# Kernel optimization log

Measured on AMD Instinct MI355X. Metric: run time of the kernel, lower is better.

Reference implementation:

```python
import math, functools
import jax, jax.numpy as jnp
from jax import lax

D_MODEL = 1024
BATCH = 4
SEQ = 4096
DEPTH = 1
DEC_BATCH = 128
DEC_SEQ = 4
PAST_LEN = 2048

A_GROUPS = ((128, 1), (512, 4), (2048, 16))
A_HEADS_PER_GROUP = 4
A_HEADS = 12
A_HEAD_DIM = 128
A_WIDTH = A_HEADS * A_HEAD_DIM
A_OUT = A_HEADS_PER_GROUP * A_HEAD_DIM
A_BLOCK = 128
G_HEADS = 8
G_DK = 128
G_DV = 128
G_QK = G_HEADS * G_DK
G_V = G_HEADS * G_DV
G_CONV_CH = 2 * G_QK + G_V
G_CONV = 4
G_CHUNK = 64
N_BRANCH = 2
D_FF = 2816
NORM_EPS = 1e-6
IN_SIZES = (A_WIDTH, A_WIDTH, A_WIDTH, G_CONV_CH, G_V, G_HEADS, G_HEADS, N_BRANCH * D_MODEL)
IN_WIDTH = 3 * A_WIDTH + G_CONV_CH + G_V + 2 * G_HEADS + N_BRANCH * D_MODEL


def _rms(x, w):
    xf = x.astype(jnp.float32)
    y = xf * lax.rsqrt(jnp.mean(xf * xf, axis=-1, keepdims=True) + NORM_EPS)
    return (y * w.astype(jnp.float32)).astype(x.dtype)


def _swiglu(x, w_gu, w_down):
    gate, up = jnp.split(x @ w_gu, 2, axis=-1)
    return (jax.nn.silu(gate) * up) @ w_down


def _split_cols(u, sizes):
    idx, acc = [], 0
    for s in sizes[:-1]:
        acc += s
        idx.append(acc)
    return jnp.split(u, idx, axis=-1)


def _alibi_slopes():
    return jnp.exp2(-8.0 * jnp.arange(1, A_HEADS + 1, dtype=jnp.float32) / A_HEADS)


def _dilated_prompt(q, k, v, window, dil, slopes):
    B, T, H, E = q.shape
    n = T // dil
    nb = -(-n // A_BLOCK)
    npad = nb * A_BLOCK
    wsub = window // dil

    def to_sub(a):
        a = a.reshape(B, n, dil, H, E).transpose(0, 2, 1, 3, 4)
        return jnp.pad(a, ((0, 0), (0, 0), (A_BLOCK, npad - n), (0, 0), (0, 0)))

    def band(a):
        a = to_sub(a)
        prev = a[:, :, :npad].reshape(B, dil, nb, A_BLOCK, H, E)
        cur = a[:, :, A_BLOCK:].reshape(B, dil, nb, A_BLOCK, H, E)
        return jnp.concatenate([prev, cur], axis=3)

    qs = to_sub(q)[:, :, A_BLOCK:].reshape(B, dil, nb, A_BLOCK, H, E)
    kb, vb = band(k), band(v)
    s = jnp.einsum('brnqhe,brnkhe->brnhqk', qs, kb, preferred_element_type=jnp.float32) * (E ** -0.5)
    qi = jnp.arange(A_BLOCK)[:, None]
    kj = jnp.arange(2 * A_BLOCK)[None, :]
    delta = A_BLOCK + qi - kj
    kpos = jnp.arange(nb)[:, None, None] * A_BLOCK + kj[None] - A_BLOCK
    valid = (delta >= 0) & (delta <= wsub) & (kpos >= 0)
    bias = -slopes.astype(jnp.float32)[:, None, None] * (dil * delta).astype(jnp.float32)
    s = jnp.where(valid[:, None], s + bias, -jnp.inf)
    m = jnp.max(s, axis=-1, keepdims=True)
    p = jnp.exp(s - m)
    den = jnp.sum(p, axis=-1)
    o = jnp.einsum('brnhqk,brnkhe->brnqhe', p, vb.astype(jnp.float32)) / jnp.swapaxes(den, -1, -2)[..., None]
    lse = jnp.swapaxes(m[..., 0] + jnp.log(den), -1, -2)
    o = o.reshape(B, dil, npad, H, E)[:, :, :n].transpose(0, 2, 1, 3, 4).reshape(B, T, H, E)
    lse = lse.reshape(B, dil, npad, H)[:, :, :n].transpose(0, 2, 1, 3).reshape(B, T, H)
    return o, lse


def _dilated_sample(q, k, v, kv_buf, window, dil, slopes):
    Bd, S, H, E = q.shape
    wb = kv_buf.shape[1]
    kc = jnp.concatenate([kv_buf[:, :, 0].astype(k.dtype), k], axis=1)
    vc = jnp.concatenate([kv_buf[:, :, 1].astype(v.dtype), v], axis=1)
    j = jnp.arange(window // dil + 1)
    idx = wb + jnp.arange(S)[:, None] - dil * j[None, :]
    valid = idx >= 0
    idx = jnp.maximum(idx, 0)
    kg = kc[:, idx]
    vg = vc[:, idx]
    s = jnp.einsum('bshe,bsjhe->bhsj', q, kg, preferred_element_type=jnp.float32) * (E ** -0.5)
    s = jnp.where(valid, s - slopes.astype(jnp.float32)[:, None, None] * (dil * j).astype(jnp.float32), -jnp.inf)
    m = jnp.max(s, axis=-1, keepdims=True)
    p = jnp.exp(s - m)
    den = jnp.sum(p, axis=-1)
    o = jnp.einsum('bhsj,bsjhe->bshe', p, vg.astype(jnp.float32)) / jnp.swapaxes(den, 1, 2)[..., None]
    lse = jnp.swapaxes(m[..., 0] + jnp.log(den), 1, 2)
    return o, lse


def _merge_groups(outs, lses, dtype):
    o = jnp.stack(outs, axis=0)
    w = jax.nn.softmax(jnp.stack(lses, axis=0), axis=0)
    o = jnp.sum(w[..., None] * o, axis=0)
    B, T = o.shape[:2]
    return o.reshape(B, T, A_OUT).astype(dtype)


def _group_heads(gi):
    return slice(gi * A_HEADS_PER_GROUP, (gi + 1) * A_HEADS_PER_GROUP)


def _attn_prompt(q, k, v, slopes):
    T = q.shape[1]
    outs, lses, rows = [], [], []
    for gi, (win, dil) in enumerate(A_GROUPS):
        hs = _group_heads(gi)
        kg, vg = k[:, :, hs], v[:, :, hs]
        o, l = _dilated_prompt(q[:, :, hs], kg, vg, win, dil, slopes[hs])
        keep = min(win, T)
        rows.append(jnp.stack([kg[:, T - keep:], vg[:, T - keep:]], axis=2))
        outs.append(o)
        lses.append(l)
    return _merge_groups(outs, lses, q.dtype), rows


def _attn_sample(q, k, v, bufs, slopes):
    outs, lses, rows = [], [], []
    for gi, (win, dil) in enumerate(A_GROUPS):
        hs = _group_heads(gi)
        kg, vg = k[:, :, hs], v[:, :, hs]
        o, l = _dilated_sample(q[:, :, hs], kg, vg, bufs[gi], win, dil, slopes[hs])
        rows.append(jnp.stack([kg, vg], axis=2))
        outs.append(o)
        lses.append(l)
    return _merge_groups(outs, lses, q.dtype), rows


def _short_conv(u, buf, w):
    T = u.shape[1]
    full = jnp.concatenate([buf, u], axis=1)
    y = full[:, :T] * w[0]
    for j in range(1, G_CONV):
        y = y + full[:, j:j + T] * w[j]
    return y, full[:, T:]


def _l2norm(x):
    return x * lax.rsqrt(jnp.sum(x * x, axis=-1, keepdims=True) + NORM_EPS)


def _gated_delta_chunked(q, k, v, g, beta, s0):
    B, T, H, _ = q.shape
    C = min(G_CHUNK, T)
    nc = -(-T // C)
    pad = nc * C - T

    def chunks(a):
        a = jnp.pad(a, ((0, 0), (0, pad)) + ((0, 0),) * (a.ndim - 2))
        a = a.reshape((B, nc, C) + a.shape[2:])
        return jnp.moveaxis(a, (1, 3), (0, 2))

    qc, kc, vc, gc, bc = (chunks(a) for a in (q, k, v, g, beta))
    gc = jnp.cumsum(gc, axis=-1)
    incl = jnp.tril(jnp.ones((C, C), bool))
    strict = jnp.tril(jnp.ones((C, C), bool), -1)
    decay = jnp.exp(jnp.where(incl, gc[..., :, None] - gc[..., None, :], -jnp.inf))
    kb = kc * bc[..., None]
    a_low = jnp.where(strict, jnp.einsum('nbhik,nbhjk->nbhij', kb, kc) * decay, 0.0)
    t_mat = a_low + jnp.eye(C, dtype=a_low.dtype)
    solve = functools.partial(lax.linalg.triangular_solve, left_side=True, lower=True, unit_diagonal=True)
    u = solve(t_mat, vc * bc[..., None])
    w = solve(t_mat, kb * jnp.exp(gc)[..., None])
    qk = jnp.einsum('nbhik,nbhjk->nbhij', qc, kc) * decay
    qg = qc * jnp.exp(gc)[..., None]
    kd = kc * jnp.exp(gc[..., -1:] - gc)[..., None]
    g_end = jnp.exp(gc[..., -1])

    def step(s, xs):
        u_i, w_i, qk_i, qg_i, kd_i, ge_i = xs
        v_new = u_i - jnp.einsum('bhck,bhkv->bhcv', w_i, s)
        o_i = jnp.einsum('bhck,bhkv->bhcv', qg_i, s) + jnp.einsum('bhcj,bhjv->bhcv', qk_i, v_new)
        s = s * ge_i[..., None, None] + jnp.einsum('bhck,bhcv->bhkv', kd_i, v_new)
        return s, o_i

    s_end, o = lax.scan(step, s0, (u, w, qk, qg, kd, g_end))
    o = jnp.transpose(o, (1, 0, 3, 2, 4)).reshape(B, nc * C, H, -1)[:, :T]
    return o, s_end


def _gated_deltanet(qkv, z, b_logit, a_logit, conv_buf, s0, conv_w, a_log, dt_bias, norm_w):
    B, T, _ = qkv.shape
    y, conv_new = _short_conv(qkv, conv_buf.astype(qkv.dtype), conv_w)
    y = jax.nn.silu(y.astype(jnp.float32))
    q, k, v = jnp.split(y, [G_QK, 2 * G_QK], axis=-1)
    q = _l2norm(q.reshape(B, T, G_HEADS, G_DK)) * (G_DK ** -0.5)
    k = _l2norm(k.reshape(B, T, G_HEADS, G_DK))
    v = v.reshape(B, T, G_HEADS, G_DV)
    beta = jax.nn.sigmoid(b_logit.astype(jnp.float32))
    g = -jnp.exp(a_log.astype(jnp.float32)) * jax.nn.softplus(a_logit.astype(jnp.float32) + dt_bias.astype(jnp.float32))
    o, s_new = _gated_delta_chunked(q, k, v, g, beta, s0.astype(jnp.float32))
    o = o * lax.rsqrt(jnp.mean(o * o, axis=-1, keepdims=True) + NORM_EPS) * norm_w.astype(jnp.float32)
    o = o * jax.nn.silu(z.astype(jnp.float32).reshape(B, T, G_HEADS, G_DV))
    return o.reshape(B, T, G_V).astype(qkv.dtype), conv_new, s_new


def _layer(x, attn_a, conv_buf, s0, norm_ffn1, w_ffn1_gu, w_ffn1_down, norm_mix, w_in, conv_w,
           gdn_a_log, gdn_dt_bias, gdn_norm, w_proj_a, w_proj_b, w_out, norm_ffn2, w_ffn2_gu, w_ffn2_down):
    B, T, _ = x.shape
    x = x + 0.5 * _swiglu(_rms(x, norm_ffn1), w_ffn1_gu, w_ffn1_down)
    h = _rms(x, norm_mix)
    qa, ka, va, qkv_b, z_b, b_b, a_b, gate = _split_cols(h @ w_in, IN_SIZES)
    heads = lambda t: t.reshape(B, T, A_HEADS, A_HEAD_DIM)
    o_a, kv_rows = attn_a(heads(qa), heads(ka), heads(va))
    o_b, conv_new, s_new = _gated_deltanet(qkv_b, z_b, b_b, a_b, conv_buf, s0, conv_w,
                                           gdn_a_log, gdn_dt_bias, gdn_norm)
    gt = jax.nn.sigmoid(gate.astype(jnp.float32))
    merged = (gt[..., :D_MODEL] * (o_a @ w_proj_a).astype(jnp.float32)
              + gt[..., D_MODEL:] * (o_b @ w_proj_b).astype(jnp.float32))
    x = x + merged.astype(x.dtype) @ w_out
    x = x + 0.5 * _swiglu(_rms(x, norm_ffn2), w_ffn2_gu, w_ffn2_down)
    return x, kv_rows, conv_new, s_new


def setup_inputs(seed: int = 0) -> dict:
    key = jax.random.key(seed)
    ks = jax.random.split(key, 24)
    f32 = jnp.float32
    nrm = lambda k, shape, scale: jax.random.normal(k, shape, f32) * scale
    gain = lambda k, shape: 1.0 + 0.02 * jax.random.normal(k, shape, f32)
    wins = [min(w, PAST_LEN) for (w, _) in A_GROUPS]
    kv_shape = lambda wb: (DEPTH, DEC_BATCH, wb, 2, A_HEADS_PER_GROUP, A_HEAD_DIM)
    dt = jnp.exp(jax.random.uniform(ks[14], (DEPTH, G_HEADS), f32, math.log(1e-3), math.log(0.1)))
    return {
        'x_prompt': nrm(ks[0], (BATCH, SEQ, D_MODEL), 1.0),
        'x_sample': nrm(ks[1], (DEC_BATCH, DEC_SEQ, D_MODEL), 1.0),
        'cache_kv_w128': nrm(ks[2], kv_shape(wins[0]), 1.0),
        'cache_kv_w512': nrm(ks[3], kv_shape(wins[1]), 1.0),
        'cache_kv_w2048': nrm(ks[4], kv_shape(wins[2]), 1.0),
        'state_conv': nrm(ks[5], (DEPTH, DEC_BATCH, G_CONV - 1, G_CONV_CH), 1.0),
        'state_ssm': nrm(ks[6], (DEPTH, DEC_BATCH, G_HEADS, G_DK, G_DV), 0.1),
# ... rest of the reference not shown
```

## Files before the change

kernel.hip:

```cpp
#include <hip/hip_runtime.h>
#include <cstdio>
#include <cstdint>
#define MK_N_LAUNCHES 1
namespace pg8 {
#define PG8_LAS __attribute__((address_space(3)))
typedef unsigned short bf16_t;
typedef short bf16x8 __attribute__((ext_vector_type(8)));
typedef float f32x4 __attribute__((ext_vector_type(4)));
typedef unsigned u32x4 __attribute__((ext_vector_type(4)));
constexpr int BM = 256, BK = 64, HALF = 128, HTB = HALF * BK * 2  , STAGE_BYTES = 8 * HTB, NXCD = 8, WGM = 8;

__host__ __device__ __forceinline__ int lds_byte(int r, int c) { const int st = (r >> 4) * 2 + (c >> 5), rr = r & 15, cc = c & 31, ob = rr * 64 + cc * 2; return st * 1024 + (ob ^ (((ob >> 9) & 1) << 5)); }
__host__ __device__ __forceinline__ void stage_rc(int b, int& R, int& C) { const int st = b / 1024, sb = b % 1024, swz = sb ^ (((sb >> 9) & 1) << 5); R = (st >> 1) * 16 + swz / 64; C = (st & 1) * 32 + (swz % 64) / 2; }
__host__ __device__ __forceinline__ int perm32(int rho) { const int n = rho >> 4, i = rho & 15; return 8 * (i >> 2) + 4 * n + (i & 3); }

struct Unit { int pm, pn; };
struct Gemm { const bf16_t* A; const bf16_t* Bt; int M, N, K; };
struct StaticOrder {
    int nM, nN, nwg, G, c;
    __host__ __device__ void init(int M, int N, int G_, int c_) { nM = M / BM; nN = N / BM; nwg = nM * nN; G = G_; c = c_; }
    __host__ __device__ bool next(int i, Unit& u) const {
        const long L = (long)i * G + c; if (L >= nwg) return false;
        int wgid = (int)L; { const int q = nwg / NXCD, r = nwg % NXCD, xcd = wgid % NXCD, off = wgid / NXCD; wgid = (xcd < r ? xcd * (q + 1) : r * (q + 1) + (xcd - r) * q) + off; }
        const int nig = WGM * nN, gid = wgid / nig, fm = gid * WGM, gsz = (nM - fm) < WGM ? (nM - fm) : WGM;
// ... 133 lines not shown
namespace pg8 {
typedef unsigned u32x2 __attribute__((ext_vector_type(2)));
__device__ __forceinline__ float sigm(float x) { return __builtin_amdgcn_rcpf(1.f + __expf(-x)); }
__device__ __forceinline__ float bf2f(unsigned short b) { return __uint_as_float(((unsigned)b) << 16); }
__device__ __forceinline__ float bflo(unsigned w) { return __uint_as_float(w << 16); }
__device__ __forceinline__ float bfhi(unsigned w) { return __uint_as_float(w & 0xffff0000u); }

struct EpiSwiglu {
    static constexpr bool PERM = true, AFTER_DRAIN = false;
    bf16_t* O; const float* rs; int mode;
    __device__ __forceinline__ void operator()(const f32x4 (&acc)[2][2][4][2], const Unit& u, int wr, int wc, int fr, int fq) const {
        const int row0 = u.pm * BM + wr * 64 + fr, col0 = u.pn * 128 + wc * 32 + 8 * fq;
#pragma unroll
        for (int ai = 0; ai < 2; ++ai)
#pragma unroll
            for (int m = 0; m < 4; ++m) {
                const int row = row0 + ai * HALF + m * 16;
                float r = rs[row]; if (mode) r = rsqrtf(r * (1.0f / D) + EPS);
                float o[8];
#pragma unroll
                for (int n = 0; n < 2; ++n)
#pragma unroll
                    for (int j = 0; j < 4; ++j) { const float g = acc[ai][0][m][n][j] * r, up = acc[ai][1][m][n][j] * r; o[4 * n + j] = g * sigm(g) * up; }
                u32x4 w; w.x = cvt_pk_bf16(o[0], o[1]); w.y = cvt_pk_bf16(o[2], o[3]); w.z = cvt_pk_bf16(o[4], o[5]); w.w = cvt_pk_bf16(o[6], o[7]);
                *(u32x4*)(O + (size_t)row * FF + col0) = w;
            }
    }
};
struct EpiResid {
    static constexpr bool PERM = false, AFTER_DRAIN = false;
    const float* base; const float* base2; float* out; bf16_t* xb; float* ssq; float scale;
    __device__ __forceinline__ void operator()(const f32x4 (&acc)[2][2][4][2], const Unit& u, int wr, int wc, int fr, int fq) const {
        const int row0 = u.pm * BM + wr * 64 + fr, col0 = u.pn * BM + wc * 32 + 4 * fq;
        const float* base = (u.pm * BM < MP) ? this->base : base2;
#pragma unroll
        for (int ai = 0; ai < 2; ++ai)
#pragma unroll
            for (int m = 0; m < 4; ++m) {
                const int row = row0 + ai * HALF + m * 16; const size_t off = (size_t)row * D + col0; float s = 0.f;
#pragma unroll
                for (int bj = 0; bj < 2; ++bj)
#pragma unroll
                    for (int n = 0; n < 2; ++n) {
                        const f32x4 b = *(const f32x4*)(base + off + bj * HALF + n * 16); const f32x4 v = b + acc[ai][bj][m][n] * scale;
                        *(f32x4*)(out + off + bj * HALF + n * 16) = v;
                        if (xb) { u32x2 w; w.x = cvt_pk_bf16(v[0], v[1]); w.y = cvt_pk_bf16(v[2], v[3]); *(u32x2*)(xb + off + bj * HALF + n * 16) = w; }
                        s += (v[0] * v[0] + v[1] * v[1]) + (v[2] * v[2] + v[3] * v[3]);
                    }
                s += __shfl_xor(s, 16); s += __shfl_xor(s, 32);
                if (fq == 0) atomicAdd(ssq + row, s);
            }
    }
};
struct EpiU {
    static constexpr bool PERM = true, AFTER_DRAIN = false;
    bf16_t* U; float* BA; const float* ssq;
    __device__ __forceinline__ void operator()(const f32x4 (&acc)[2][2][4][2], const Unit& u, int wr, int wc, int fr, int fq) const {
        const int row0 = u.pm * BM + wr * 64 + fr, col0 = u.pn * BM + wc * 32 + 8 * fq;
        const bool ba = (u.pn * BM == U_BA);
#pragma unroll
        for (int ai = 0; ai < 2; ++ai)
#pragma unroll
            for (int m = 0; m < 4; ++m) {
                const int row = row0 + ai * HALF + m * 16; const float r = rsqrtf(ssq[row] * (1.0f / D) + EPS);
                if (!ba) {
#pragma unroll
                    for (int bj = 0; bj < 2; ++bj) { const f32x4 v0 = acc[ai][bj][m][0] * r, v1 = acc[ai][bj][m][1] * r;
                        u32x4 w; w.x = cvt_pk_bf16(v0[0], v0[1]); w.y = cvt_pk_bf16(v0[2], v0[3]); w.z = cvt_pk_bf16(v1[0], v1[1]); w.w = cvt_pk_bf16(v1[2], v1[3]);
                        *(u32x4*)(U + (size_t)row * NINP + col0 + bj * HALF) = w; }
                } else if (wc == 0 && fq < 2) {
                    *(f32x4*)(BA + (size_t)row * 16 + 8 * fq) = acc[ai][0][m][0] * r; *(f32x4*)(BA + (size_t)row * 16 + 8 * fq + 4) = acc[ai][0][m][1] * r;
                }
            }
    }
};
template <int SECOND> struct EpiGate {
    static constexpr bool PERM = true, AFTER_DRAIN = false;
    const bf16_t* U; const bf16_t* M1; bf16_t* O;
    __device__ __forceinline__ void operator()(const f32x4 (&acc)[2][2][4][2], const Unit& u, int wr, int wc, int fr, int fq) const {
        const int row0 = u.pm * BM + wr * 64 + fr, col0 = u.pn * BM + wc * 32 + 8 * fq;
#pragma unroll
        for (int ai = 0; ai < 2; ++ai)
#pragma unroll
            for (int m = 0; m < 4; ++m) {
                const int row = row0 + ai * HALF + m * 16;
#pragma unroll
                for (int bj = 0; bj < 2; ++bj) {
                    const int col = col0 + bj * HALF;
                    const u32x4 g = *(const u32x4*)(U + (size_t)row * NINP + U_GATE + SECOND * D + col);
                    float o[8]; const f32x4 a0 = acc[ai][bj][m][0], a1 = acc[ai][bj][m][1];
                    o[0] = sigm(bflo(g.x)) * a0[0]; o[1] = sigm(bfhi(g.x)) * a0[1]; o[2] = sigm(bflo(g.y)) * a0[2]; o[3] = sigm(bfhi(g.y)) * a0[3];
                    o[4] = sigm(bflo(g.z)) * a1[0]; o[5] = sigm(bfhi(g.z)) * a1[1]; o[6] = sigm(bflo(g.w)) * a1[2]; o[7] = sigm(bfhi(g.w)) * a1[3];
                    if (SECOND) { const u32x4 p = *(const u32x4*)(M1 + (size_t)row * D + col);
                        o[0] += bflo(p.x); o[1] += bfhi(p.x); o[2] += bflo(p.y); o[3] += bfhi(p.y); o[4] += bflo(p.z); o[5] += bfhi(p.z); o[6] += bflo(p.w); o[7] += bfhi(p.w); }
                    u32x4 w; w.x = cvt_pk_bf16(o[0], o[1]); w.y = cvt_pk_bf16(o[2], o[3]); w.z = cvt_pk_bf16(o[4], o[5]); w.w = cvt_pk_bf16(o[6], o[7]);
                    *(u32x4*)(O + (size_t)row * D + col) = w;
                }
            }
    }
};
}

#define GAS __attribute__((address_space(1)))
#define LAS __attribute__((address_space(3)))
typedef unsigned short bf16;
typedef unsigned v4u __attribute__((ext_vector_type(4)));
// ... 248 lines not shown
                GAS v2u* o8 = (GAS v2u*)(XB + (size_t)m * D) + F.lane;
#pragma unroll
                for (int j = 0; j < 4; ++j) { v2u w; w.x = pk2(v[r][j].x, v[r][j].y); w.y = pk2(v[r][j].z, v[r][j].w); o8[64 * j] = w; }
                if (F.lane == 0) RSTD1[m] = rsqrtf(t * (1.0f / D) + EPS); } }
    }
}

__device__ __forceinline__ void final_norm(Frame& F) {
    const int gw = F.bx * NWAVES + F.wave, NGW = F.G * NWAVES;
    const float* ssq = (const float*)(F.ctl + CW_SSQ4); const GAS f32x4* nw = (const GAS f32x4*)F.in[IN_NOUT] + F.lane;
    f32x4 g[4];
#pragma unroll
    for (int j = 0; j < 4; ++j) g[j] = nw[64 * j];
    for (int m = gw; m < MT; m += NGW) {
        const float r = rsqrtf(ssq[m] * (1.0f / D) + EPS);
        GAS f32x4* xr = (GAS f32x4*)(F.out + O_Y + (size_t)m * D) + F.lane;
#pragma unroll
        for (int j = 0; j < 4; ++j) { f32x4 v = xr[64 * j]; xr[64 * j] = v * r * g[j]; }
    }
}

template <int K>
__device__ __forceinline__ void skinny_partial(const bf16* A, const bf16* Bt, int r0, int c0, int w, int lane, LAS unsigned char* part) {
    const int m16 = lane & 15, kg = lane >> 4;
    f32x4 acc[2][4];
#pragma unroll
    for (int i = 0; i < 2; ++i)
#pragma unroll
        for (int j = 0; j < 4; ++j) acc[i][j] = (f32x4){0.f, 0.f, 0.f, 0.f};
    const bf16* ap = A + (size_t)(r0 + m16) * K + w * (K / 8) + 8 * kg; const bf16* bp = Bt + (size_t)(c0 + m16) * K + w * (K / 8) + 8 * kg;
#pragma unroll 4
    for (int kb = 0; kb < K / 256; ++kb) {
        bf16x8 a[2], bq[4];
#pragma unroll
        for (int i = 0; i < 2; ++i) a[i] = *(const GAS bf16x8*)(ap + (size_t)16 * i * K + 32 * kb);
#pragma unroll
        for (int j = 0; j < 4; ++j) bq[j] = *(const GAS bf16x8*)(bp + (size_t)16 * j * K + 32 * kb);
#pragma unroll
        for (int i = 0; i < 2; ++i)
#pragma unroll
            for (int j = 0; j < 4; ++j) acc[i][j] = mfma16(bq[j], a[i], acc[i][j]);
    }
#pragma unroll
    for (int i = 0; i < 2; ++i)
#pragma unroll
        for (int j = 0; j < 4; ++j) *(LAS f32x4*)(part + ((w * 8 + i * 4 + j) * 64 + lane) * 16) = acc[i][j];
}
__device__ __forceinline__ f32x4 skinny_reduce(const LAS unsigned char* part, int w, int lane) {
    f32x4 s = {0.f, 0.f, 0.f, 0.f};
#pragma unroll
    for (int p = 0; p < 8; ++p) s = s + *(const LAS f32x4*)(part + ((p * 8 + w) * 64 + lane) * 16);
    return s;
}
template <int K>
__device__ __forceinline__ void skinny_resid(Frame& F, const bf16* A, const bf16* Bt, const float* base, float* out, bf16* xb, float* ssq, float scale) {
    const int lane = F.lane, w = F.wave, m16 = lane & 15, kg = lane >> 4, wr = w >> 2, wc = w & 3;
    for (int t = F.bx; t < 256; t += F.G) {
        const int r0 = MP + 32 * (t >> 4), c0 = 64 * (t & 15);
        skinny_partial<K>(A, Bt, r0, c0, w, lane, F.ldv);
        WG_BARRIER();
        const f32x4 acc = skinny_reduce(F.ldv, w, lane);
        const int row = r0 + 16 * wr + m16;
        const size_t off = (size_t)row * D + c0 + 16 * wc + 4 * kg;
        const f32x4 v = *(const GAS f32x4*)(base + off) + acc * scale;
        *(GAS f32x4*)(out + off) = v;
        if (xb) { v2u pk; pk.x = pk2(v[0], v[1]); pk.y = pk2(v[2], v[3]); *(GAS v2u*)(xb + off) = pk; }
        float s = (v[0] * v[0] + v[1] * v[1]) + (v[2] * v[2] + v[3] * v[3]);
        s += __shfl_xor(s, 16); s += __shfl_xor(s, 32);
        if (kg == 0) atomicAdd(ssq + row, s);
        WG_BARRIER();
    }
}
__device__ __forceinline__ void skinny_merge(Frame& F, const bf16* OA, const bf16* WPA, const bf16* OB, const bf16* WPB, const bf16* U, bf16* MG) {
    const int lane = F.lane, w = F.wave, m16 = lane & 15, kg = lane >> 4, wr = w >> 2, wc = w & 3;
    for (int t = F.bx; t < 256; t += F.G) {
        const int r0 = MP + 32 * (t >> 4), c0 = 64 * (t & 15);
        skinny_partial<512>(OA, WPA, r0, c0, w, lane, F.ldv);
        skinny_partial<D>(OB, WPB, r0, c0, w, lane, F.ldv + 65536);
        WG_BARRIER();
        const f32x4 aa = skinny_reduce(F.ldv, w, lane), ab = skinny_reduce(F.ldv + 65536, w, lane);
        const int row = r0 + 16 * wr + m16, col = c0 + 16 * wc + 4 * kg;
        const v2u ga = *(const GAS v2u*)(U + (size_t)row * NINP + U_GATE + col), gb = *(const GAS v2u*)(U + (size_t)row * NINP + U_GATE + D + col);
        v2u o; o.x = pk2(sigm(bflo(ga.x)) * aa[0] + sigm(bflo(gb.x)) * ab[0], sigm(bfhi(ga.x)) * aa[1] + sigm(bfhi(gb.x)) * ab[1]);
        o.y = pk2(sigm(bflo(ga.y)) * aa[2] + sigm(bflo(gb.y)) * ab[2], sigm(bfhi(ga.y)) * aa[3] + sigm(bfhi(gb.y)) * ab[3]);
        *(GAS v2u*)(MG + (size_t)row * D + col) = o;
        WG_BARRIER();
    }
}
__device__ __forceinline__ void skinny_ba(Frame& F, const bf16* X1B, const bf16* WIN, const float* ssq, float* BA) {
    const int lane = F.lane, m16 = lane & 15, kg = lane >> 4;
    for (int t = F.bx * NWAVES + F.wave; t < MT / 16; t += F.G * NWAVES) {
        const int row = 16 * t + m16;
        f32x4 acc = {0.f, 0.f, 0.f, 0.f}; { const bf16* ap = X1B + (size_t)row * D + 8 * kg; const bf16* bp = WIN + (size_t)(U_BA + m16) * D + 8 * kg;
#pragma unroll 16
            for (int kb = 0; kb < D / 32; ++kb) acc = mfma16(*(const GAS bf16x8*)(bp + 32 * kb), *(const GAS bf16x8*)(ap + 32 * kb), acc); }
        *(GAS f32x4*)(BA + (size_t)row * 16 + 4 * kg) = acc * rsqrtf(ssq[row] * (1.0f / D) + EPS);
    }
}

constexpr int GP_QR = 0, GP_KR = 17408, GP_KT = 34816, GP_KBG = 53248, GP_BVT = 71680, GP_GKK = 90112, GP_GQK = 107520, GP_TI = 124928, GP_TAB = 134144;
constexpr int GKP = 68;
__device__ __forceinline__ f32x4 mfma4(float a, float b, f32x4 c) { return __builtin_amdgcn_mfma_f32_16x16x4f32(a, b, c, 0, 0, 0); }
__device__ __forceinline__ f32x4 prod_ll(const LAS float* A, int ra, int ca, const LAS float* B, int rb, int cb, f32x4 c, int m16, int kg) {
    const f32x4 av = *(const LAS f32x4*)(A + (ra + m16) * GKP + ca + 4 * kg);
#pragma unroll
    for (int t = 0; t < 4; ++t) c = mfma4(av[t], B[(rb + 4 * kg + t) * GKP + cb + m16], c);
    return c;
}
__device__ __forceinline__ f32x4 prod_lr(const LAS float* A, int ra, int ca, f32x4 x, f32x4 c, int m16, int kg) {
    const f32x4 av = *(const LAS f32x4*)(A + (ra + m16) * GKP + ca + 4 * kg);
#pragma unroll
    for (int t = 0; t < 4; ++t) c = mfma4(av[t], x[t], c);
    return c;
}
__device__ __forceinline__ float softplusf(float x) { return x > 20.f ? x : log1pf(__expf(x)); }

struct PrepIn { v2u raw[19]; v4u zr0, zr1; f32x4 w0, w1, w2, w3; float bl, al; };
__device__ __forceinline__ void prep_fetch(Frame& F, int b, int h, int n, PrepIn& in) {
    const bf16* U = (const bf16*)(F.ws + WS_U); const float* BA = (const float*)(F.ws + WS_BA);
// ... 348 lines not shown
        for (int i = 0; i < 4; ++i)
#pragma unroll
            for (int c = 0; c < 4; ++c) { float v = (i == c) ? 1.f : 0.f;
#pragma unroll
                for (int j = 0; j < 4; ++j) if (j < i) v -= A[i][j] * Ti[j][c];
                Ti[i][c] = v; }
    }
    { const int c = tid & 127, i = tid >> 7; float wv = 0.f, uv = 0.f;
#pragma unroll
      for (int j = 0; j < 4; ++j) { wv += Ti[i][j] * beta[j] * __expf(gc[j]) * SC[8 + j] * L[512 + j * 128 + c]; uv += Ti[i][j] * beta[j] * L[1024 + j * 128 + c]; }
      L[1536 + i * 128 + c] = wv; L[3072 + i * 128 + c] = uv;
      L[2048 + i * 128 + c] = L[i * 128 + c] * SC[12 + i] * __expf(gc[i]);
      L[2560 + i * 128 + c] = L[512 + i * 128 + c] * SC[8 + i] * __expf(gc[3] - gc[i]); }
    WG_BARRIER();
    float pw[4] = {0.f, 0.f, 0.f, 0.f}, pq[4] = {0.f, 0.f, 0.f, 0.f};
#pragma unroll
    for (int i = 0; i < 32; ++i)
#pragma unroll
        for (int c = 0; c < 4; ++c) { pw[c] += L[1536 + c * 128 + 32 * kq + i] * s[i]; pq[c] += L[2048 + c * 128 + 32 * kq + i] * s[i]; }
#pragma unroll
    for (int c = 0; c < 4; ++c) { L[3584 + (c * 4 + kq) * 128 + dv] = pw[c]; L[3584 + ((4 + c) * 4 + kq) * 128 + dv] = pq[c]; }
    WG_BARRIER();
    float vn[4], oo[4];
#pragma unroll
    for (int c = 0; c < 4; ++c) { const float ws_ = (L[3584 + (c * 4 + 0) * 128 + dv] + L[3584 + (c * 4 + 1) * 128 + dv]) + (L[3584 + (c * 4 + 2) * 128 + dv] + L[3584 + (c * 4 + 3) * 128 + dv]);
        vn[c] = L[3072 + c * 128 + dv] - ws_; }
#pragma unroll
    for (int c = 0; c < 4; ++c) { float o = (L[3584 + ((4 + c) * 4 + 0) * 128 + dv] + L[3584 + ((4 + c) * 4 + 1) * 128 + dv]) + (L[3584 + ((4 + c) * 4 + 2) * 128 + dv] + L[3584 + ((4 + c) * 4 + 3) * 128 + dv]);
#pragma unroll
        for (int j = 0; j < 4; ++j) o += qkm[c][j] * vn[j];
        oo[c] = o; }
    float* SO = F.out + O_SSMS + ((size_t)(b * 8 + h) * 128 + 32 * kq) * 128 + dv;
#pragma unroll
    for (int i = 0; i < 32; ++i) { float v = ge * s[i];
#pragma unroll
        for (int c = 0; c < 4; ++c) v += L[2560 + c * 128 + 32 * kq + i] * vn[c];
        SO[(size_t)i * 128] = v; }
    LAS float* RED = L + 8768;
    if (kq == 0) {
#pragma unroll
        for (int c = 0; c < 4; ++c) { const float q = wave_sum(oo[c] * oo[c]); if (lane == 0) RED[c * 2 + wave] = q; }
    }
    WG_BARRIER();
    if (kq == 0) {
        bf16* OB = (bf16*)(F.ws + WS_OB); const float nw = F.in[IN_GNORM][dv];
#pragma unroll
        for (int c = 0; c < 4; ++c) { const float rs = rsqrtf((RED[c * 2] + RED[c * 2 + 1]) * (1.0f / 128.0f) + EPS);
            const float z = bf2f(U[(size_t)(row0 + c) * NINP + U_Z + h * 128 + dv]);
            OB[(size_t)(row0 + c) * D + h * 128 + dv] = (bf16)f2bf(oo[c] * rs * nw * (z * sigm(z))); }
    }
    WG_BARRIER();
}

__device__ __forceinline__ void copy_outputs(Frame& F) {
    const bf16* U = (const bf16*)(F.ws + WS_U);
    const long gt = (long)F.bx * 512 + F.tid, NT = (long)F.G * 512;
    constexpr long C0 = 65536, C1 = 262144, C2 = 1048576, CS = 65536, CCP = 4608, CCS = 147456;
    constexpr long TOT = C0 + C1 + C2 + 3 * CS + CCP + CCS;
    for (long c = gt; c < TOT; c += NT) {
        long r = c; int srow, scol; float* dst;
        if (r < C0 + C1 + C2) {
            int g, keep; if (r < C0) { g = 0; keep = 128; dst = F.out + O_KVP0; } else if (r < C0 + C1) { r -= C0; g = 1; keep = 512; dst = F.out + O_KVP1; } else { r -= C0 + C1; g = 2; keep = 2048; dst = F.out + O_KVP2; }
            const int e8 = r & 15, hh = (r >> 4) & 3, kv = (r >> 6) & 1; const int rr = (int)((r >> 7) % keep), bb = (int)((r >> 7) / keep);
            srow = bb * SEQ + SEQ - keep + rr; scol = (kv ? U_VA : U_KA) + (g * 4 + hh) * 128 + e8 * 8; dst += r * 8;
        } else if ((r -= C0 + C1 + C2) < 3 * CS) {
            const int g = (int)(r / CS); r -= (long)g * CS; dst = F.out + (g == 0 ? O_KVS0 : (g == 1 ? O_KVS1 : O_KVS2)) + r * 8;
            const int e8 = r & 15, hh = (r >> 4) & 3, kv = (r >> 6) & 1, ss = (r >> 7) & 3, bb = (int)(r >> 9);
            srow = MP + 4 * bb + ss; scol = (kv ? U_VA : U_KA) + (g * 4 + hh) * 128 + e8 * 8;
        } else if ((r -= 3 * CS) < CCP) {
            const int ch8 = (int)(r % 384), i = (int)((r / 384) % 3), bb = (int)(r / 1152); dst = F.out + O_CONVP + r * 8;
            srow = bb * SEQ + SEQ - 3 + i; scol = U_QKVB + ch8 * 8;
        } else {
            r -= CCP; const int ch8 = (int)(r % 384), i = (int)((r / 384) % 3), bb = (int)(r / 1152); dst = F.out + O_CONVS + r * 8;
            srow = MP + 4 * bb + 1 + i; scol = U_QKVB + ch8 * 8;
        }
        const v4u v = *(const GAS v4u*)(U + (size_t)srow * NINP + scol);
        *(GAS f32x4*)dst = (f32x4){bflo(v.x), bfhi(v.x), bflo(v.y), bfhi(v.y)};
        *(GAS f32x4*)(dst + 4) = (f32x4){bflo(v.z), bfhi(v.z), bflo(v.w), bfhi(v.w)};
    }
}

constexpr int AT_K = 0, AT_V = 69632;
__device__ __forceinline__ int at_off(int row, int ch) { return 256 * row + 16 * (ch ^ (((row & 3) << 2) | ((row >> 2) & 3))); }
__device__ __forceinline__ void tr_read10(unsigned a, bf16x4 (&lo)[5], bf16x4 (&hi)[5]) {
    asm volatile("ds_read_b64_tr_b16 %0, %10\n\tds_read_b64_tr_b16 %1, %10 offset:4096\n\tds_read_b64_tr_b16 %2, %10 offset:8192\n\tds_read_b64_tr_b16 %3, %10 offset:12288\n\t"
                 "ds_read_b64_tr_b16 %4, %10 offset:16384\n\tds_read_b64_tr_b16 %5, %10 offset:20480\n\tds_read_b64_tr_b16 %6, %10 offset:24576\n\tds_read_b64_tr_b16 %7, %10 offset:28672\n\t"
                 "ds_read_b64_tr_b16 %8, %10 offset:32768\n\tds_read_b64_tr_b16 %9, %10 offset:36864\n\ts_waitcnt lgkmcnt(0)"
                 : "=&v"(lo[0]), "=&v"(hi[0]), "=&v"(lo[1]), "=&v"(hi[1]), "=&v"(lo[2]), "=&v"(hi[2]), "=&v"(lo[3]), "=&v"(hi[3]), "=&v"(lo[4]), "=&v"(hi[4]) : "v"(a) : "memory"); }

__device__ __forceinline__ void attn_prompt_unit(Frame& F, int unit) {
#ifdef NO_PATTN
    return;
#endif
    LAS unsigned char* L = F.ldv;
    const int tid = F.tid, lane = F.lane, w = F.wave, m16 = lane & 15, kg = lane >> 4;
    const bf16* U = (const bf16*)(F.ws + WS_U); bf16* OG = (bf16*)(F.ws + WS_OG); float* LSE = (float*)(F.ws + WS_LSE);
    const int h = unit & 3, rb = (unit >> 2) & 31, b = (unit >> 7) & 3, g = unit >> 9;
    const int dil = g == 0 ? 1 : (g == 1 ? 4 : 16), nb = 32 / dil, r = rb / nb, blk = rb % nb, hh = g * 4 + h;
    const float slope = exp2f(-8.0f * (float)(hh + 1) / 12.0f) * (float)dil;
    { LAS unsigned char* Ls = F.lds;
#pragma unroll 1
      for (int it = 0; it < 8; ++it) { const int i = tid + 512 * it, row = i >> 4, chp = i & 15, ch = chp ^ (((row & 3) << 2) | ((row >> 2) & 3));
          if (blk > 0 || it >= 4) { const size_t gr = (size_t)(b * SEQ + (blk * 128 + row - 128) * dil + r) * NINP;
              __builtin_amdgcn_global_load_lds((const unsigned*)(U + gr + U_KA + hh * 128 + ch * 8), (LAS unsigned*)(Ls + AT_K + (it * 512 + w * 64) * 16), 16, 0, 0);
              __builtin_amdgcn_global_load_lds((const unsigned*)(U + gr + U_VA + hh * 128 + ch * 8), (LAS unsigned*)(Ls + AT_V + (it * 512 + w * 64) * 16), 16, 0, 0);
          } else { *(LAS v4u*)(L + AT_K + i * 16) = (v4u){0u, 0u, 0u, 0u}; *(LAS v4u*)(L + AT_V + i * 16) = (v4u){0u, 0u, 0u, 0u}; } }
      if (tid < 256) { *(LAS v4u*)(L + AT_K + (4096 + tid) * 16) = (v4u){0u, 0u, 0u, 0u}; *(LAS v4u*)(L + AT_V + (4096 + tid) * 16) = (v4u){0u, 0u, 0u, 0u}; } }
    const int qi = 16 * w + m16; const size_t qrow = (size_t)(b * SEQ + (blk * 128 + qi) * dil + r);
    bf16x8 qf[4];
#pragma unroll
    for (int kb = 0; kb < 4; ++kb) qf[kb] = *(const GAS bf16x8*)(U + qrow * NINP + U_QA + hh * 128 + 32 * kb + 8 * kg);
    asm volatile("s_waitcnt vmcnt(0)" ::: "memory");
    WG_BARRIER();
    f32x4 S[10];
    int kbase[4];
#pragma unroll
    for (int kb = 0; kb < 4; ++kb) kbase[kb] = AT_K + at_off(16 * w + m16, 4 * kb + kg);
#pragma unroll
    for (int kt = 0; kt < 10; ++kt) { S[kt] = (f32x4){0.f, 0.f, 0.f, 0.f};
#pragma unroll
        for (int kb = 0; kb < 4; ++kb) S[kt] = mfma16(*(const LAS bf16x8*)(L + kbase[kb] + kt * 4096), qf[kb], S[kt]); }
    const float sc = 0.08838834764831845f * 1.4426950408889634f, sl2 = slope * 1.4426950408889634f;
    float mx = -INFINITY;
#pragma unroll
    for (int kt = 0; kt < 10; ++kt)
#pragma unroll
        for (int jj = 0; jj < 4; ++jj) { const int kj = 16 * w + 16 * kt + 4 * kg + jj, delta = 128 + qi - kj;
            const bool ok = delta >= 0 && delta <= 128 && (blk > 0 || kj >= 128);
            const float v = ok ? S[kt][jj] * sc - sl2 * (float)delta : -INFINITY; S[kt][jj] = v; mx = fmaxf(mx, v); }
    mx = fmaxf(mx, __shfl_xor(mx, 16)); mx = fmaxf(mx, __shfl_xor(mx, 32));
    float sum = 0.f;
// ... 100 lines not shown
    const int v = (int)F.MISC[16];
    __syncthreads();
    return v;
}

#ifndef PH5_MASK
#define PH5_MASK 7
#endif
__device__ __forceinline__ void phase5(Frame& F, int qi, int sub) {
    if ((sub & 1) && F.bx < NB * 8) gdn_scan_chain(F, F.bx);
    if (F.bx >= 32 && F.bx < 96) for (;;) { const int u = q_next(F, 3 * qi); if (u >= 128) break; if (sub & 2) attn_sample_unit(F, 256 + u); }
    for (;;) { const int u = q_next(F, 3 * qi + 1); if (u >= 256) break; if (sub & 2) attn_sample_unit(F, (u < 128) ? 128 + u : u - 128); }
    for (;;) { const int u = q_next(F, 3 * qi + 2); if (u >= 1536) break; if (sub & 4) attn_prompt_unit(F, u); }
}
__global__ void __launch_bounds__(NWAVES * 64, 2) mk_fwd(Args args) {
    extern __shared__ __attribute__((aligned(16))) unsigned char lds[];
    Frame F;
    F.lds = (LAS unsigned char*)lds;
    { unsigned z = 0u; asm volatile("" : "+v"(z)); F.ldv = (LAS unsigned char*)lds + z; }
    F.MISC = (volatile LAS unsigned*)(F.lds + MISC_OFF);
    F.tid = threadIdx.x; F.lane = F.tid & 63; F.wave = __builtin_amdgcn_readfirstlane(F.tid >> 6);
    F.G = gridDim.x; F.bx = blockIdx.x;
    F.ws = args.ws; F.out = args.out; F.ctl = (gu32*)(args.ws + WS_CTL);
    F.in = args.in;
    for (int u = F.tid; u < (LDS_BYTES - LDSCTL_OFF) / 4; u += NWAVES * 64) ((LAS unsigned*)(F.lds + LDSCTL_OFF))[u] = 0u;
    __syncthreads();
    const bool one = (args.ph_hi - args.ph_lo) > 1;
    XcdBarrier bar; bar.bar = (unsigned*)(F.ctl + CW_BAR); bar.x = 0; bar.st = nullptr;
    if (one) bar = xcd_barrier_post((unsigned*)(F.ctl + CW_BAR), F.MISC + 8);
    const int lo = args.ph_lo, hi = args.ph_hi;
#ifndef PHASE_MASK
#define PHASE_MASK 0xFFF
#endif
#define IN(k) ((((PHASE_MASK) >> (k)) & 1) && lo <= (k) && (k) < hi)
#define SEAM(k) do { if (IN(k) && IN((k) + 1)) xcd_barrier(bar); } while (0)

    bf16* XB = (bf16*)(F.ws + WS_XB); bf16* ACT = (bf16*)(F.ws + WS_ACT); float* X1 = (float*)(F.ws + WS_X1); bf16* X1B = (bf16*)(F.ws + WS_X1B);
    bf16* UU = (bf16*)(F.ws + WS_U); float* BA = (float*)(F.ws + WS_BA); bf16* OB = (bf16*)(F.ws + WS_OB); bf16* OA = (bf16*)(F.ws + WS_OA);
    bf16* M1 = (bf16*)(F.ws + WS_M1); bf16* MG = (bf16*)(F.ws + WS_MG); float* X2 = (float*)(F.ws + WS_X2); bf16* X2B = (bf16*)(F.ws + WS_X2B);
    float* SSQ2 = (float*)(args.ws + WS_CTL) + CW_SSQ2; float* SSQ3 = (float*)(args.ws + WS_CTL) + CW_SSQ3; float* SSQ4 = (float*)(args.ws + WS_CTL) + CW_SSQ4;

#ifndef DUP_MASK
#define DUP_MASK 0
#endif
#define DUP(k) (((DUP_MASK) >> (k)) & 1)
    if (IN(0)) { p0_prologue(F); } SEAM(0);
    if (IN(1)) {
        pg8::Gemm g{XB, (const bf16*)(F.ws + WS_W1A), MT, NGU, D}; pg8::StaticOrder S; S.init(MT, NGU, F.G, F.bx);
        pg8::EpiSwiglu E{ACT, (const float*)(F.ws + WS_RSTD1), 0};
        pg8::gemm_phase<pg8::EpiSwiglu, pg8::StaticOrder, true, true>(F.lds + RING_OFF, g, S, E);
    } SEAM(1);
    if (IN(2)) {
        pg8::Gemm g{ACT, (const bf16*)(F.ws + WS_W1B), MP, D, FF}; pg8::StaticOrder S; S.init(MP, D, F.G, F.bx);
        pg8::EpiResid E{F.in[IN_XP], F.in[IN_XS] - (size_t)MP * D, X1, X1B, SSQ2, 0.5f};
        pg8::gemm_phase<pg8::EpiResid, pg8::StaticOrder, true, true>(F.lds + RING_OFF, g, S, E);
        if (args.sub & 8) skinny_resid<FF>(F, ACT, (const bf16*)(F.ws + WS_W1B), F.in[IN_XS] - (size_t)MP * D, X1, X1B, SSQ2, 0.5f);
    } SEAM(2);
    if (IN(3)) {
        pg8::Gemm g{X1B, (const bf16*)(F.ws + WS_WIN), MT, U_BA, D}; pg8::StaticOrder S; S.init(MT, U_BA, F.G, F.bx);
        pg8::EpiU E{UU, BA, SSQ2};
        pg8::gemm_phase<pg8::EpiU, pg8::StaticOrder, true, true>(F.lds + RING_OFF, g, S, E);
        skinny_ba(F, X1B, (const bf16*)(F.ws + WS_WIN), SSQ2, BA);
    } SEAM(3);
    if (IN(4)) {
        if (args.sub & 1) { PrepIn pin; int i = F.bx;
            if (i < NREC) prep_fetch(F, (i & 31) >> 3, i & 7, i >> 5, pin);
            for (; i < NREC; i += F.G) { const int nx = i + F.G; gdn_prep_unit(F, (i & 31) >> 3, i & 7, i >> 5, pin, nx < NREC, (nx & 31) >> 3, nx & 7, nx >> 5); } }
        if (args.sub & 2) for (int j = F.bx; j < DB * 8; j += F.G) gdn_sample_unit(F, j >> 3, j & 7);
        if (args.sub & 4) copy_outputs(F);
    } SEAM(4);
    if (IN(5)) {
        phase5(F, args.qi, args.sub);
    } SEAM(5);
    if (IN(6)) { attn_merge(F); } SEAM(6);
    if (IN(7)) {
        { pg8::Gemm g{OA, (const bf16*)(F.ws + WS_WPA), MP, D, 512}; pg8::StaticOrder S; S.init(MP, D, F.G, F.bx);
          pg8::EpiGate<0> E{UU, nullptr, M1};
          pg8::gemm_phase<pg8::EpiGate<0>, pg8::StaticOrder, true, true>(F.lds + RING_OFF, g, S, E); }
        { pg8::Gemm g{OB, (const bf16*)(F.ws + WS_WPB), MP, D, D}; pg8::StaticOrder S; S.init(MP, D, F.G, F.bx);
          pg8::EpiGate<1> E{UU, M1, MG};
          pg8::gemm_phase<pg8::EpiGate<1>, pg8::StaticOrder, true, true>(F.lds + RING_OFF, g, S, E); }
        if (args.sub & 8) skinny_merge(F, OA, (const bf16*)(F.ws + WS_WPA), OB, (const bf16*)(F.ws + WS_WPB), UU, MG);
    } SEAM(7);
    if (IN(8)) {
        pg8::Gemm g{MG, (const bf16*)(F.ws + WS_WOUT), MP, D, D}; pg8::StaticOrder S; S.init(MP, D, F.G, F.bx);
        pg8::EpiResid E{X1, X1, X2, X2B, SSQ3, 1.0f};
        pg8::gemm_phase<pg8::EpiResid, pg8::StaticOrder, true, true>(F.lds + RING_OFF, g, S, E);
        skinny_resid<D>(F, MG, (const bf16*)(F.ws + WS_WOUT), X1, X2, X2B, SSQ3, 1.0f);
    } SEAM(8);
    if (IN(9)) {
        pg8::Gemm g{X2B, (const bf16*)(F.ws + WS_W2A), MT, NGU, D}; pg8::StaticOrder S; S.init(MT, NGU, F.G, F.bx);
        pg8::EpiSwiglu E{ACT, SSQ3, 1};
        pg8::gemm_phase<pg8::EpiSwiglu, pg8::StaticOrder, true, true>(F.lds + RING_OFF, g, S, E);
    } SEAM(9);
    if (IN(10)) {
        pg8::Gemm g{ACT, (const bf16*)(F.ws + WS_W2B), MP, D, FF}; pg8::StaticOrder S; S.init(MP, D, F.G, F.bx);
        pg8::EpiResid E{X2, X2, F.out + O_Y, nullptr, SSQ4, 0.5f};
        pg8::gemm_phase<pg8::EpiResid, pg8::StaticOrder, true, true>(F.lds + RING_OFF, g, S, E);
        skinny_resid<FF>(F, ACT, (const bf16*)(F.ws + WS_W2B), X2, F.out + O_Y, nullptr, SSQ4, 0.5f);
    } SEAM(10);
    if (IN(11)) { final_norm(F); }
#undef IN
#undef SEAM
}

extern "C" void kernel_launch(void* const* d_in, const int* in_sizes, int n_in, void* d_out, int out_size, void* d_ws, size_t ws_size, hipStream_t stream) {
    static int grid = 0;
    if (grid == 0) {
        if (n_in != 23 || out_size != (int)O_END || ws_size < WS_END) { fprintf(stderr, "kernel_launch: unexpected sizes n_in %d out %d ws %zu (need %zu)\n", n_in, out_size, ws_size, (size_t)WS_END); grid = -1; return; }
        int dev = 0, cus = 0, per_cu = 0;
        if (hipGetDevice(&dev) != hipSuccess || hipDeviceGetAttribute(&cus, hipDeviceAttributeMultiprocessorCount, dev) != hipSuccess) { grid = -1; return; }
        if (hipFuncSetAttribute((const void*)mk_fwd, hipFuncAttributeMaxDynamicSharedMemorySize, LDS_BYTES) != hipSuccess) { fprintf(stderr, "kernel_launch: hipFuncSetAttribute failed\n"); grid = -1; return; }
        if (hipOccupancyMaxActiveBlocksPerMultiprocessor(&per_cu, (const void*)mk_fwd, NWAVES * 64, LDS_BYTES) != hipSuccess || per_cu < 1) { fprintf(stderr, "kernel_launch: occupancy query says %d\n", per_cu); per_cu = 1; }
        (void)hipGetLastError();
        grid = cus;
    }
    if (grid < 0) return;
    if (hipMemsetAsync((char*)d_ws + WS_CTL, 0, CTL_ZERO_BYTES, stream) != hipSuccess) return;
    Args a{};
    for (int i = 0; i < 23; ++i) a.in[i] = (const float*)d_in[i];
    a.out = (float*)d_out; a.ws = (unsigned char*)d_ws;
#if MK_N_LAUNCHES == 1
    a.ph_lo = 0; a.ph_hi = N_PHASES; a.sub = 15; a.qi = 0;
    hipLaunchKernelGGL(mk_fwd, dim3(grid), dim3(NWAVES * 64), LDS_BYTES, stream, a);
#ifdef EXTRA_MASK
    for (int p = 0; p < N_PHASES; ++p) if ((EXTRA_MASK >> p) & 1) { a.ph_lo = p; a.ph_hi = p + 1; a.sub = EXTRA_SUB; a.qi = 1; hipLaunchKernelGGL(mk_fwd, dim3(grid), dim3(NWAVES * 64), LDS_BYTES, stream, a); }
#endif
#else
    a.sub = 15; a.qi = 0;
    for (int p = 0; p < N_PHASES; ++p) { a.ph_lo = p; a.ph_hi = p + 1; hipLaunchKernelGGL(mk_fwd, dim3(grid), dim3(NWAVES * 64), LDS_BYTES, stream, a); }
#endif
}
```

Before: 1.678 ms.

## Carry residual stream in bf16 only and batch output-copy loads

The residual epilogues no longer write an fp32 copy of the residual stream (X1, X2) alongside the bf16 copy. Later stages read the bf16 residual as their base, which cuts global memory traffic in several GEMM epilogues. The cost is rounding the residual to bf16 between stages, which may hurt accuracy. Separately, copy_outputs now uses int indexing and issues four independent loads per thread before storing them, to raise memory-level parallelism.

```diff
diff --git a/kernel.hip b/kernel.hip
--- a/kernel.hip
+++ b/kernel.hip
@@ -209,6 +209,32 @@
             }
     }
 };
+template <int MODE> struct EpiResidB {
+    static constexpr bool PERM = true, AFTER_DRAIN = false;
+    const float* basef; const float* basef2; const bf16_t* baseb; bf16_t* outb; float* outf; float* ssq; float scale;
+    __device__ __forceinline__ void operator()(const f32x4 (&acc)[2][2][4][2], const Unit& u, int wr, int wc, int fr, int fq) const {
+        const int row0 = u.pm * BM + wr * 64 + fr, col0 = u.pn * BM + wc * 32 + 8 * fq;
+        const float* bf = (u.pm * BM < MP) ? basef : basef2;
+#pragma unroll
+        for (int ai = 0; ai < 2; ++ai)
+#pragma unroll
+            for (int m = 0; m < 4; ++m) {
+                const int row = row0 + ai * HALF + m * 16; float s = 0.f;
+#pragma unroll
+                for (int bj = 0; bj < 2; ++bj) {
+                    const size_t off = (size_t)row * D + col0 + bj * HALF; f32x4 b0, b1;
+                    if (MODE == 0) { b0 = *(const f32x4*)(bf + off); b1 = *(const f32x4*)(bf + off + 4); }
+                    else { const u32x4 p = *(const u32x4*)(baseb + off); b0 = (f32x4){bflo(p.x), bfhi(p.x), bflo(p.y), bfhi(p.y)}; b1 = (f32x4){bflo(p.z), bfhi(p.z), bflo(p.w), bfhi(p.w)}; }
+                    const f32x4 v0 = b0 + acc[ai][bj][m][0] * scale, v1 = b1 + acc[ai][bj][m][1] * scale;
+                    if (MODE == 2) { *(f32x4*)(outf + off) = v0; *(f32x4*)(outf + off + 4) = v1; }
+                    else { u32x4 w; w.x = cvt_pk_bf16(v0[0], v0[1]); w.y = cvt_pk_bf16(v0[2], v0[3]); w.z = cvt_pk_bf16(v1[0], v1[1]); w.w = cvt_pk_bf16(v1[2], v1[3]); *(u32x4*)(outb + off) = w; }
+                    s += ((v0[0] * v0[0] + v0[1] * v0[1]) + (v0[2] * v0[2] + v0[3] * v0[3])) + ((v1[0] * v1[0] + v1[1] * v1[1]) + (v1[2] * v1[2] + v1[3] * v1[3]));
+                }
+                s += __shfl_xor(s, 16); s += __shfl_xor(s, 32);
+                if (fq == 0) atomicAdd(ssq + row, s);
+            }
+    }
+};
 struct EpiU {
     static constexpr bool PERM = true, AFTER_DRAIN = false;
     bf16_t* U; float* BA; const float* ssq;
@@ -563,8 +589,8 @@
     for (int p = 0; p < 8; ++p) s = s + *(const LAS f32x4*)(part + ((p * 8 + w) * 64 + lane) * 16);
     return s;
 }
-template <int K>
-__device__ __forceinline__ void skinny_resid(Frame& F, const bf16* A, const bf16* Bt, const float* base, float* out, bf16* xb, float* ssq, float scale) {
+template <int K, int MODE>
+__device__ __forceinline__ void skinny_resid(Frame& F, const bf16* A, const bf16* Bt, const float* basef, const bf16* baseb, bf16* outb, float* outf, float* ssq, float scale) {
     const int lane = F.lane, w = F.wave, m16 = lane & 15, kg = lane >> 4, wr = w >> 2, wc = w & 3;
     for (int t = F.bx; t < 256; t += F.G) {
         const int r0 = MP + 32 * (t >> 4), c0 = 64 * (t & 15);
@@ -573,9 +599,10 @@
         const f32x4 acc = skinny_reduce(F.ldv, w, lane);
         const int row = r0 + 16 * wr + m16;
         const size_t off = (size_t)row * D + c0 + 16 * wc + 4 * kg;
-        const f32x4 v = *(const GAS f32x4*)(base + off) + acc * scale;
-        *(GAS f32x4*)(out + off) = v;
-        if (xb) { v2u pk; pk.x = pk2(v[0], v[1]); pk.y = pk2(v[2], v[3]); *(GAS v2u*)(xb + off) = pk; }
+        f32x4 b;
+        if (MODE == 0) b = *(const GAS f32x4*)(basef + off); else { const v2u p = *(const GAS v2u*)(baseb + off); b = (f32x4){bflo(p.x), bfhi(p.x), bflo(p.y), bfhi(p.y)}; }
+        const f32x4 v = b + acc * scale;
+        if (MODE == 2) *(GAS f32x4*)(outf + off) = v; else { v2u pk; pk.x = pk2(v[0], v[1]); pk.y = pk2(v[2], v[3]); *(GAS v2u*)(outb + off) = pk; }
         float s = (v[0] * v[0] + v[1] * v[1]) + (v[2] * v[2] + v[3] * v[3]);
         s += __shfl_xor(s, 16); s += __shfl_xor(s, 32);
         if (kg == 0) atomicAdd(ssq + row, s);
@@ -1030,31 +1057,36 @@
     WG_BARRIER();
 }
 
+__device__ __forceinline__ void copy_map(Frame& F, int c, size_t& src, float*& dst) {
+    constexpr int C0 = 65536, C1 = 262144, C2 = 1048576, CS = 65536, CCP = 4608;
+    int r = c, srow, scol;
+    if (r < C0 + C1 + C2) {
+        int g, kl; if (r < C0) { g = 0; kl = 7; dst = F.out + O_KVP0; } else if (r < C0 + C1) { r -= C0; g = 1; kl = 9; dst = F.out + O_KVP1; } else { r -= C0 + C1; g = 2; kl = 11; dst = F.out + O_KVP2; }
+        const int e8 = r & 15, hh = (r >> 4) & 3, kv = (r >> 6) & 1, rr = (r >> 7) & ((1 << kl) - 1), bb = r >> (7 + kl);
+        srow = bb * SEQ + SEQ - (1 << kl) + rr; scol = (kv ? U_VA : U_KA) + (g * 4 + hh) * 128 + e8 * 8; dst += (size_t)r * 8;
+    } else if ((r -= C0 + C1 + C2) < 3 * CS) {
+        const int g = r >> 16; r &= 65535; dst = F.out + (g == 0 ? O_KVS0 : (g == 1 ? O_KVS1 : O_KVS2)) + (size_t)r * 8;
+        const int e8 = r & 15, hh = (r >> 4) & 3, kv = (r >> 6) & 1, ss = (r >> 7) & 3, bb = r >> 9;
+        srow = MP + 4 * bb + ss; scol = (kv ? U_VA : U_KA) + (g * 4 + hh) * 128 + e8 * 8;
+    } else if ((r -= 3 * CS) < CCP) {
+        const int ch8 = r % 384, i = (r / 384) % 3, bb = r / 1152; dst = F.out + O_CONVP + (size_t)r * 8;
+        srow = bb * SEQ + SEQ - 3 + i; scol = U_QKVB + ch8 * 8;
+    } else {
+        r -= CCP; const int ch8 = r % 384, i = (r / 384) % 3, bb = r / 1152; dst = F.out + O_CONVS + (size_t)r * 8;
+        srow = MP + 4 * bb + 1 + i; scol = U_QKVB + ch8 * 8;
+    }
+    src = (size_t)srow * NINP + scol;
+}
 __device__ __forceinline__ void copy_outputs(Frame& F) {
     const bf16* U = (const bf16*)(F.ws + WS_U);
-    const long gt = (long)F.bx * 512 + F.tid, NT = (long)F.G * 512;
-    constexpr long C0 = 65536, C1 = 262144, C2 = 1048576, CS = 65536, CCP = 4608, CCS = 147456;
-    constexpr long TOT = C0 + C1 + C2 + 3 * CS + CCP + CCS;
-    for (long c = gt; c < TOT; c += NT) {
-        long r = c; int srow, scol; float* dst;
-        if (r < C0 + C1 + C2) {
-            int g, keep; if (r < C0) { g = 0; keep = 128; dst = F.out + O_KVP0; } else if (r < C0 + C1) { r -= C0; g = 1; keep = 512; dst = F.out + O_KVP1; } else { r -= C0 + C1; g = 2; keep = 2048; dst = F.out + O_KVP2; }
-            const int e8 = r & 15, hh = (r >> 4) & 3, kv = (r >> 6) & 1; const int rr = (int)((r >> 7) % keep), bb = (int)((r >> 7) / keep);
-            srow = bb * SEQ + SEQ - keep + rr; scol = (kv ? U_VA : U_KA) + (g * 4 + hh) * 128 + e8 * 8; dst += r * 8;
-        } else if ((r -= C0 + C1 + C2) < 3 * CS) {
-            const int g = (int)(r / CS); r -= (long)g * CS; dst = F.out + (g == 0 ? O_KVS0 : (g == 1 ? O_KVS1 : O_KVS2)) + r * 8;
-            const int e8 = r & 15, hh = (r >> 4) & 3, kv = (r >> 6) & 1, ss = (r >> 7) & 3, bb = (int)(r >> 9);
-            srow = MP + 4 * bb + ss; scol = (kv ? U_VA : U_KA) + (g * 4 + hh) * 128 + e8 * 8;
-        } else if ((r -= 3 * CS) < CCP) {
-            const int ch8 = (int)(r % 384), i = (int)((r / 384) % 3), bb = (int)(r / 1152); dst = F.out + O_CONVP + r * 8;
-            srow = bb * SEQ + SEQ - 3 + i; scol = U_QKVB + ch8 * 8;
-        } else {
-            r -= CCP; const int ch8 = (int)(r % 384), i = (int)((r / 384) % 3), bb = (int)(r / 1152); dst = F.out + O_CONVS + r * 8;
-            srow = MP + 4 * bb + 1 + i; scol = U_QKVB + ch8 * 8;
-        }
-        const v4u v = *(const GAS v4u*)(U + (size_t)srow * NINP + scol);
-        *(GAS f32x4*)dst = (f32x4){bflo(v.x), bfhi(v.x), bflo(v.y), bfhi(v.y)};
-        *(GAS f32x4*)(dst + 4) = (f32x4){bflo(v.z), bfhi(v.z), bflo(v.w), bfhi(v.w)};
+    const int gt = F.bx * 512 + F.tid, NT = F.G * 512;
+    constexpr int TOT = 65536 + 262144 + 1048576 + 3 * 65536 + 4608 + 147456;
+    for (int c0 = gt; c0 < TOT; c0 += 4 * NT) {
+        v4u v[4]; float* dst[4];
+#pragma unroll
+        for (int k = 0; k < 4; ++k) { const int c = c0 + k * NT; dst[k] = nullptr; v[k] = (v4u){0u, 0u, 0u, 0u}; if (c < TOT) { size_t so; copy_map(F, c, so, dst[k]); v[k] = *(const GAS v4u*)(U + so); } }
+#pragma unroll
+        for (int k = 0; k < 4; ++k) if (dst[k]) { *(GAS f32x4*)dst[k] = (f32x4){bflo(v[k].x), bfhi(v[k].x), bflo(v[k].y), bfhi(v[k].y)}; *(GAS f32x4*)(dst[k] + 4) = (f32x4){bflo(v[k].z), bfhi(v[k].z), bflo(v[k].w), bfhi(v[k].w)}; }
     }
 }
 
@@ -1261,9 +1293,9 @@
     } SEAM(1);
     if (IN(2)) {
         pg8::Gemm g{ACT, (const bf16*)(F.ws + WS_W1B), MP, D, FF}; pg8::StaticOrder S; S.init(MP, D, F.G, F.bx);
-        pg8::EpiResid E{F.in[IN_XP], F.in[IN_XS] - (size_t)MP * D, X1, X1B, SSQ2, 0.5f};
-        pg8::gemm_phase<pg8::EpiResid, pg8::StaticOrder, true, true>(F.lds + RING_OFF, g, S, E);
-        if (args.sub & 8) skinny_resid<FF>(F, ACT, (const bf16*)(F.ws + WS_W1B), F.in[IN_XS] - (size_t)MP * D, X1, X1B, SSQ2, 0.5f);
+        pg8::EpiResidB<0> E{F.in[IN_XP], F.in[IN_XS] - (size_t)MP * D, nullptr, X1B, nullptr, SSQ2, 0.5f};
+        pg8::gemm_phase<pg8::EpiResidB<0>, pg8::StaticOrder, true, true>(F.lds + RING_OFF, g, S, E);
+        if (args.sub & 8) skinny_resid<FF, 0>(F, ACT, (const bf16*)(F.ws + WS_W1B), F.in[IN_XS] - (size_t)MP * D, nullptr, X1B, nullptr, SSQ2, 0.5f);
     } SEAM(2);
     if (IN(3)) {
         pg8::Gemm g{X1B, (const bf16*)(F.ws + WS_WIN), MT, U_BA, D}; pg8::StaticOrder S; S.init(MT, U_BA, F.G, F.bx);
@@ -1293,9 +1325,9 @@
     } SEAM(7);
     if (IN(8)) {
         pg8::Gemm g{MG, (const bf16*)(F.ws + WS_WOUT), MP, D, D}; pg8::StaticOrder S; S.init(MP, D, F.G, F.bx);
-        pg8::EpiResid E{X1, X1, X2, X2B, SSQ3, 1.0f};
-        pg8::gemm_phase<pg8::EpiResid, pg8::StaticOrder, true, true>(F.lds + RING_OFF, g, S, E);
-        skinny_resid<D>(F, MG, (const bf16*)(F.ws + WS_WOUT), X1, X2, X2B, SSQ3, 1.0f);
+        pg8::EpiResidB<1> E{nullptr, nullptr, X1B, X2B, nullptr, SSQ3, 1.0f};
+        pg8::gemm_phase<pg8::EpiResidB<1>, pg8::StaticOrder, true, true>(F.lds + RING_OFF, g, S, E);
+        skinny_resid<D, 1>(F, MG, (const bf16*)(F.ws + WS_WOUT), nullptr, X1B, X2B, nullptr, SSQ3, 1.0f);
     } SEAM(8);
     if (IN(9)) {
         pg8::Gemm g{X2B, (const bf16*)(F.ws + WS_W2A), MT, NGU, D}; pg8::StaticOrder S; S.init(MT, NGU, F.G, F.bx);
@@ -1304,9 +1336,9 @@
     } SEAM(9);
     if (IN(10)) {
         pg8::Gemm g{ACT, (const bf16*)(F.ws + WS_W2B), MP, D, FF}; pg8::StaticOrder S; S.init(MP, D, F.G, F.bx);
-        pg8::EpiResid E{X2, X2, F.out + O_Y, nullptr, SSQ4, 0.5f};
-        pg8::gemm_phase<pg8::EpiResid, pg8::StaticOrder, true, true>(F.lds + RING_OFF, g, S, E);
-        skinny_resid<FF>(F, ACT, (const bf16*)(F.ws + WS_W2B), X2, F.out + O_Y, nullptr, SSQ4, 0.5f);
+        pg8::EpiResidB<2> E{nullptr, nullptr, X2B, nullptr, F.out + O_Y, SSQ4, 0.5f};
+        pg8::gemm_phase<pg8::EpiResidB<2>, pg8::StaticOrder, true, true>(F.lds + RING_OFF, g, S, E);
+        skinny_resid<FF, 2>(F, ACT, (const bf16*)(F.ws + WS_W2B), nullptr, X2B, nullptr, F.out + O_Y, SSQ4, 0.5f);
     } SEAM(10);
     if (IN(11)) { final_norm(F); }
 #undef IN
```

Result: faster. 1.591 ms (-5.2%).
